# Kernel optimization log

Measured on AMD Instinct MI355X. Metric: run time of the kernel, lower is better.

## Reference

```python
import jax
import jax.numpy as jnp
from jax import lax

D_MODEL = 2048
BATCH = 8
SEQ = 2048
DEPTH = 4
DEC_BATCH = 8
DEC_SEQ = 4096

N_MIXERS = 3
N_MLA_LAYERS = (DEPTH + 2) // N_MIXERS
N_HGRN_LAYERS = (DEPTH + 1) // N_MIXERS
N_FNET_LAYERS = DEPTH // N_MIXERS

MLA_HEADS = 16
Q_LORA_RANK = 512
KV_LORA_RANK = 512
QK_NOPE_DIM = 128
QK_ROPE_DIM = 64
QK_HEAD_DIM = QK_NOPE_DIM + QK_ROPE_DIM
V_HEAD_DIM = 128
ROPE_THETA = 10000.0
Q_BLOCK = 128

HGRN_HEADS = 16
HGRN_KEY_DIM = 128
HGRN_VAL_DIM = D_MODEL // HGRN_HEADS
HGRN_KEY_WIDTH = HGRN_HEADS * HGRN_KEY_DIM
HGRN_CHUNK = 64

FNET_GROUPS = 4
FNET_GROUP_DIM = D_MODEL // FNET_GROUPS

MEM_TOKENS = 256
MEM_HEADS = 4
MEM_HEAD_DIM = 128

D_FF = 4 * D_MODEL
EPS = 1e-6


def rms_norm(x, g):
    xf = x.astype(jnp.float32)
    y = xf * lax.rsqrt(jnp.mean(xf * xf, axis=-1, keepdims=True) + EPS)
    return (y * g.astype(jnp.float32)).astype(x.dtype)


def rope_cos_sin(length, dim):
    inv = 1.0 / (ROPE_THETA ** (jnp.arange(0, dim, 2, dtype=jnp.float32) / dim))
    ang = jnp.arange(length, dtype=jnp.float32)[:, None] * inv[None, :]
    return jnp.cos(ang), jnp.sin(ang)


def apply_rope(x, cos, sin):
    half = x.shape[-1] // 2
    xf = x.astype(jnp.float32)
    x1, x2 = xf[..., :half], xf[..., half:]
    c = cos[None, :, None, :]
    s = sin[None, :, None, :]
    return jnp.concatenate([x1 * c - x2 * s, x1 * s + x2 * c], axis=-1).astype(x.dtype)


def dense_bidirectional_attention(q, k, v, scale):
    B, L, H, Dk = q.shape
    nb = L // Q_BLOCK
    qb = q.reshape(B, nb, Q_BLOCK, H, Dk).transpose(1, 0, 2, 3, 4)

    def one_block(qi):
        s = jnp.einsum('bqhd,bkhd->bhqk', qi, k, preferred_element_type=jnp.float32) * scale
        p = jax.nn.softmax(s, axis=-1)
        return jnp.einsum('bhqk,bkhd->bqhd', p.astype(v.dtype), v)

    o = lax.map(one_block, qb)
    return o.transpose(1, 0, 2, 3, 4).reshape(B, L, H, v.shape[-1])


def mla_mixer(h, w_in, q_a_g, kv_a_g, w_q_b, w_kv_b, q_n_g, k_n_g, w_o):
    B, L, _ = h.shape
    proj = h @ w_in
    q_lat, kv_lat, k_rope = jnp.split(proj, [Q_LORA_RANK, Q_LORA_RANK + KV_LORA_RANK], axis=-1)
    q = (rms_norm(q_lat, q_a_g) @ w_q_b).reshape(B, L, MLA_HEADS, QK_HEAD_DIM)
    kv = (rms_norm(kv_lat, kv_a_g) @ w_kv_b).reshape(B, L, MLA_HEADS, QK_NOPE_DIM + V_HEAD_DIM)
    k_nope, v = jnp.split(kv, [QK_NOPE_DIM], axis=-1)
    k_rope = jnp.broadcast_to(k_rope[:, :, None, :], (B, L, MLA_HEADS, QK_ROPE_DIM))
    k = jnp.concatenate([k_nope, k_rope], axis=-1)
    q = rms_norm(q, q_n_g)
    k = rms_norm(k, k_n_g)
    cos, sin = rope_cos_sin(L, QK_ROPE_DIM)
    q = jnp.concatenate([q[..., :QK_NOPE_DIM], apply_rope(q[..., QK_NOPE_DIM:], cos, sin)], axis=-1)
    k = jnp.concatenate([k[..., :QK_NOPE_DIM], apply_rope(k[..., QK_NOPE_DIM:], cos, sin)], axis=-1)
    o = dense_bidirectional_attention(q, k, v, QK_HEAD_DIM ** -0.5)
    return o.reshape(B, L, MLA_HEADS * V_HEAD_DIM) @ w_o


def chunk_gated_scan(q, k, v, log_f):
    B, L, H, K = q.shape
    V = v.shape[-1]
    C = HGRN_CHUNK
    nc = L // C

    def to_chunks(a):
        return a.reshape(B, nc, C, H, a.shape[-1]).transpose(1, 0, 3, 2, 4)

    mask = jnp.tril(jnp.ones((C, C), dtype=bool))[None, None, :, :, None]

    def step(S, inp):
        qi, ki, vi, gi = inp
        b = jnp.cumsum(gi, axis=2)
        diff = b[:, :, :, None, :] - b[:, :, None, :, :]
        decay = jnp.exp(jnp.where(mask, diff, -jnp.inf))
        att = jnp.einsum('bhtk,bhsk,bhtsk->bhts', qi, ki, decay)
        o_intra = jnp.einsum('bhts,bhsv->bhtv', att, vi)
        o_inter = jnp.einsum('bhtk,bhkv->bhtv', qi * jnp.exp(b), S)
        b_last = b[:, :, -1:, :]
        S_new = jnp.exp(b_last)[:, :, 0, :, None] * S + jnp.einsum('bhsk,bhsv->bhkv', ki * jnp.exp(b_last - b), vi)
        return S_new, o_intra + o_inter

    S0 = jnp.zeros((B, H, K, V), jnp.float32)
    _, o = lax.scan(step, S0, (to_chunks(q), to_chunks(k), to_chunks(v), to_chunks(log_f)))
    return o.transpose(1, 0, 3, 2, 4).reshape(B, L, H, V)


def forget_gate(f_logits, lb):
    z = f_logits.astype(jnp.float32)
    log_f = jnp.logaddexp(jnp.log(lb), jnp.log1p(-lb) + jax.nn.log_sigmoid(z))
    k = (1.0 - lb) * jax.nn.sigmoid(-z)
    return log_f, k


def hgrn2_mixer(h, w_in, lb_fwd, lb_bwd, o_norm_g, w_o):
    B, L, _ = h.shape
    kw = HGRN_KEY_WIDTH
    q, f_fw, f_bw, i_in, g = jnp.split(h @ w_in, [kw, 2 * kw, 3 * kw, 3 * kw + D_MODEL], axis=-1)

    def heads(a):
        return a.reshape(B, L, HGRN_HEADS, -1)

    def flip(a):
        return jnp.flip(a, axis=1)

    q = heads(q.astype(jnp.float32))
    v = heads(i_in.astype(jnp.float32))
    lf_f, k_f = forget_gate(f_fw, lb_fwd)
    lf_b, k_b = forget_gate(f_bw, lb_bwd)
    o_fwd = chunk_gated_scan(q, heads(k_f), v, heads(lf_f))
    o_bwd = flip(chunk_gated_scan(flip(q), flip(heads(k_b)), flip(v), flip(heads(lf_b))))
    o = rms_norm(o_fwd + o_bwd, o_norm_g) * jax.nn.silu(heads(g.astype(jnp.float32)))
    return o.reshape(B, L, D_MODEL).astype(h.dtype) @ w_o


def fourier_mixer(h, w_o):
    B, L, _ = h.shape
    hg = h.astype(jnp.float32).reshape(B, L, FNET_GROUPS, FNET_GROUP_DIM)
    mixed = jnp.fft.fftn(hg, axes=(1, 3), norm='ortho').real
    return mixed.reshape(B, L, D_MODEL).astype(h.dtype) @ w_o


def memory_cross_attention(h, m, w_q, w_kv, q_g, k_g, w_o):
    B, L, _ = h.shape
    M = m.shape[1]
    q = rms_norm((h @ w_q).reshape(B, L, MEM_HEADS, MEM_HEAD_DIM), q_g)
    k, v = jnp.split(m @ w_kv, 2, axis=-1)
    k = rms_norm(k.reshape(B, M, MEM_HEADS, MEM_HEAD_DIM), k_g)
    v = v.reshape(B, M, MEM_HEADS, MEM_HEAD_DIM)
    s = jnp.einsum('bqhd,bkhd->bhqk', q, k, preferred_element_type=jnp.float32) * (MEM_HEAD_DIM ** -0.5)
    p = jax.nn.softmax(s, axis=-1)
    o = jnp.einsum('bhqk,bkhd->bqhd', p.astype(v.dtype), v)
    return o.reshape(B, L, MEM_HEADS * MEM_HEAD_DIM) @ w_o


def squared_relu_mlp(h, w1, w2):
    return jnp.square(jax.nn.relu(h @ w1)) @ w2


def run_trunk(x, mem, p):
    lb_all = jnp.cumsum(jax.nn.softmax(p['hgrn_lb_logits'].astype(jnp.float32), axis=0), axis=0)
    lb_all = lb_all - lb_all[:1]
    for i in range(DEPTH):
        kind = i % N_MIXERS
        j = i // N_MIXERS
        h = rms_norm(x, p['norm_mix_g'][i])
        if kind == 0:
            y = mla_mixer(h, p['mla_w_in'][j], p['mla_q_a_norm_g'][j], p['mla_kv_a_norm_g'][j],
                          p['mla_w_q_b'][j], p['mla_w_kv_b'][j], p['mla_q_norm_g'][j],
                          p['mla_k_norm_g'][j], p['mla_w_o'][j])
        elif kind == 1:
            y = hgrn2_mixer(h, p['hgrn_w_in'][j], lb_all[i, 0], lb_all[i, 1],
                            p['hgrn_o_norm_g'][j], p['hgrn_w_o'][j])
        else:
            y = fourier_mixer(h, p['fnet_w_o'][j])
        x = x + y
        x = x + memory_cross_attention(rms_norm(x, p['norm_xq_g'][i]), rms_norm(mem, p['norm_mem_g'][i]),
                                       p['mem_w_q'][i], p['mem_w_kv'][i], p['mem_q_norm_g'][i],
                                       p['mem_k_norm_g'][i], p['mem_w_o'][i])
        x = x + squared_relu_mlp(rms_norm(x, p['norm_mlp_g'][i]), p['mlp_w1'][i], p['mlp_w2'][i])
    return x


def setup_inputs(seed: int = 0) -> dict:
    key = jax.random.key(seed)
    ks = iter(jax.random.split(key, 48))

    def w(shape):
        return jax.random.normal(next(ks), shape, jnp.float32) * (shape[-2] ** -0.5)

    def gain(shape):
        return 1.0 + 0.02 * jax.random.normal(next(ks), shape, jnp.float32)

    def act(shape):
        return jax.random.normal(next(ks), shape, jnp.float32)

    na, nb, nf = N_MLA_LAYERS, N_HGRN_LAYERS, N_FNET_LAYERS
    return {
        'x_prompt': act((BATCH, SEQ, D_MODEL)),
        'x_sample': act((DEC_BATCH, DEC_SEQ, D_MODEL)),
        'mem_prompt': act((BATCH, MEM_TOKENS, D_MODEL)),
        'mem_sample': act((DEC_BATCH, MEM_TOKENS, D_MODEL)),
        'norm_mix_g': gain((DEPTH, D_MODEL)),
        'mla_w_in': w((na, D_MODEL, Q_LORA_RANK + KV_LORA_RANK + QK_ROPE_DIM)),
        'mla_q_a_norm_g': gain((na, Q_LORA_RANK)),
        'mla_kv_a_norm_g': gain((na, KV_LORA_RANK)),
        'mla_w_q_b': w((na, Q_LORA_RANK, MLA_HEADS * QK_HEAD_DIM)),
        'mla_w_kv_b': w((na, KV_LORA_RANK, MLA_HEADS * (QK_NOPE_DIM + V_HEAD_DIM))),
        'mla_q_norm_g': gain((na, QK_HEAD_DIM)),
        'mla_k_norm_g': gain((na, QK_HEAD_DIM)),
        'mla_w_o': w((na, MLA_HEADS * V_HEAD_DIM, D_MODEL)),
        'hgrn_w_in': w((nb, D_MODEL, 3 * HGRN_KEY_WIDTH + 2 * D_MODEL)),
        'hgrn_lb_logits': jax.random.normal(next(ks), (DEPTH, 2, HGRN_KEY_WIDTH), jnp.float32),
        'hgrn_o_norm_g': gain((nb, HGRN_VAL_DIM)),
        'hgrn_w_o': w((nb, D_MODEL, D_MODEL)),
        'fnet_w_o': w((nf, D_MODEL, D_MODEL)),
# ... rest of the reference not shown
```

## Files before the change

### kernel.hip

```cpp
#include <hip/hip_runtime.h>
#include <cstdio>
#include <cstdint>

#ifndef PHMASK
#define PHMASK 0xFFFFFFFFFFFFFFFFull
#endif
#ifndef REPMASK
#define REPMASK 0x0ull
#endif
#ifndef N_LAUNCH_MODE
#define N_LAUNCH_MODE 0
#endif

#define LAS __attribute__((address_space(3)))
#define GAS __attribute__((address_space(1)))
typedef unsigned short bf16;
typedef short bf16x8 __attribute__((ext_vector_type(8)));
typedef short s16x4 __attribute__((ext_vector_type(4)));
typedef float f32x4 __attribute__((ext_vector_type(4)));
typedef float f32x2 __attribute__((ext_vector_type(2)));
typedef float f32x16 __attribute__((ext_vector_type(16)));
typedef unsigned u32x4 __attribute__((ext_vector_type(4)));
typedef unsigned u32x2 __attribute__((ext_vector_type(2)));

// ... 70 lines not shown
        u.a = A + (size_t)u.pm * 256 * lda * 2; u.b = B + (size_t)u.pn * 256 * ldb * 2; u.ooff = 0; u.aoff = 0; u.roff = 0; return true;
    }
};

template <int RS  , int ACT  > struct EpiBf16 {
    static constexpr bool PERM = true;
    bf16* O; int ldc; const float* rs; int rsw; float cs;
    __device__ __forceinline__ void operator()(const f32x4 (&acc)[2][2][4][2], const Unit& u, int wr, int wc, int fr, int fq) const {
        const int row0 = u.pm * BM + wr * 64 + fr, col0 = u.pn * BM + wc * 32 + 8 * fq;
#pragma unroll
        for (int ai = 0; ai < 2; ++ai)
#pragma unroll
            for (int m = 0; m < 4; ++m) { const int row = row0 + ai * HALF + m * 16; float s = cs;
                if (RS == 1) s *= rs[row];
                if (RS == 2) s *= rsqrtf(rs[2 * row + rsw] * (1.0f / 512.0f) + EPS);
                bf16* rowp = O + u.ooff + (size_t)row * ldc + col0;
#pragma unroll
                for (int bj = 0; bj < 2; ++bj) { f32x4 v0 = acc[ai][bj][m][0] * s, v1 = acc[ai][bj][m][1] * s;
                    if (RS == 4) { const f32x4 c0 = *(const f32x4*)(rs + u.roff + col0 + bj * HALF), c1 = *(const f32x4*)(rs + u.roff + col0 + bj * HALF + 4); v0 = v0 * c0; v1 = v1 * c1; }
                    if (RS == 5) { const f32x4 c0 = *(const f32x4*)(rs + u.roff + col0 + bj * HALF), c1 = *(const f32x4*)(rs + u.roff + col0 + bj * HALF + 4); const float sg = (row & 1) ? -s : s; v0 = v0 + c0 * sg; v1 = v1 + c1 * sg; }
                    if (ACT == 1) {
#pragma unroll
                        for (int j = 0; j < 4; ++j) { const float a = fmaxf(v0[j], 0.f), b = fmaxf(v1[j], 0.f); v0[j] = a * a; v1[j] = b * b; } }
                    u32x4 w; w.x = cvt_pk_bf16(v0[0], v0[1]); w.y = cvt_pk_bf16(v0[2], v0[3]); w.z = cvt_pk_bf16(v1[0], v1[1]); w.w = cvt_pk_bf16(v1[2], v1[3]);
                    *(u32x4*)(rowp + bj * HALF) = w; } }
    }
};
template <bool FINAL> struct EpiResid {
    static constexpr bool PERM = true;
    bf16* Xb; float* ssp; float* out;
// ... 405 lines not shown
    LDS_WAIT(); asm volatile("" ::: "memory");
}
__device__ __forceinline__ void rms_row_to_bf16(const float* __restrict__ xrow, const float* __restrict__ g, bf16* __restrict__ orow, int lane) {
    const f32x4* xr = (const f32x4*)xrow + lane; f32x4 v[8]; float s = 0.f;
#pragma unroll
    for (int j = 0; j < 8; ++j) { v[j] = xr[64 * j]; s += (v[j].x * v[j].x + v[j].y * v[j].y) + (v[j].z * v[j].z + v[j].w * v[j].w); }
    const float r = rsqrtf(wave_sum(s, lane) * (1.f / D) + EPS);
    u32x2* o8 = (u32x2*)orow + lane;
#pragma unroll
    for (int j = 0; j < 8; ++j) { const f32x4 gg = ((const f32x4*)g)[lane + 64 * j]; u32x2 w; w.x = cvt_pk_bf16(v[j].x * r * gg.x, v[j].y * r * gg.y); w.y = cvt_pk_bf16(v[j].z * r * gg.z, v[j].w * r * gg.w); o8[64 * j] = w; }
}

template <int NK>
__device__ __forceinline__ void hgrn_scan_item(const bf16* __restrict__ Zv, int row0, int L, int hh, int dir, int kbase, const float* __restrict__ lbl, bf16* __restrict__ Oo,
                                               LAS unsigned char* lds, const unsigned char* lds_gen, int tid, int lane, int wave) {
    constexpr int NPAIR = NK / 2, NPART = 512 / NPAIR, SPT = 64 / NPART, QROW = NK * 2 + 16, ND0 = NK / 16, NKB = NK / 32;
    LAS unsigned char* QT = lds; LAS unsigned char* KT = lds + 64 * QROW; LAS unsigned char* KTT = lds + 128 * QROW; LAS unsigned char* VL = lds + 53248;
    LAS float* TOT = (LAS float*)(lds + 69632); LAS float* FAC = (LAS float*)(lds + 73728);
    const int kp = tid % NPAIR, part = tid / NPAIR, r32 = lane & 31, hi = lane >> 5, sr = tid >> 4, sc = (tid & 15) * 8;
    const int vst0 = att::v_st(sr, sc), vst1 = att::v_st(32 + sr, sc);
    const int nchunk = L >> 6, zc = hh * 128 + kbase + 2 * kp;
    float lb0, lb1; { const float* lg = lbl + dir * 2048 + zc; const f32x2 l0 = *(const f32x2*)lg, l1 = *(const f32x2*)(lg + 4096), l2 = *(const f32x2*)(lg + 8192), l3 = *(const f32x2*)(lg + 12288);
        { const float mx = fmaxf(fmaxf(l0.x, l1.x), fmaxf(l2.x, l3.x)); const float e0 = __expf(l0.x - mx), e1 = __expf(l1.x - mx), e2 = __expf(l2.x - mx), e3 = __expf(l3.x - mx); lb0 = e1 / (e0 + e1 + e2 + e3); }
        { const float mx = fmaxf(fmaxf(l0.y, l1.y), fmaxf(l2.y, l3.y)); const float e0 = __expf(l0.y - mx), e1 = __expf(l1.y - mx), e2 = __expf(l2.y - mx), e3 = __expf(l3.y - mx); lb1 = e1 / (e0 + e1 + e2 + e3); } }
    f32x16 St[NKB];
#pragma unroll
    for (int i = 0; i < NKB; ++i) St[i] = f32x16{};
    unsigned hq_[SPT], hz_[SPT]; bf16x8 rv0, rv1;
#define HG_POS(n) (dir ? (L - 1 - (n)) : (n))
#define HG_LOAD(ch) do { _Pragma("unroll") for (int i = 0; i < SPT; ++i) { const int n = (ch) * 64 + part * SPT + i; const bf16* zr = Zv + (size_t)(row0 + HG_POS(n)) * 10240 + zc; hq_[i] = *(const unsigned*)zr; hz_[i] = *(const unsigned*)(zr + 2048 + dir * 2048); } \
        rv0 = *(const bf16x8*)(Zv + (size_t)(row0 + HG_POS((ch) * 64 + sr)) * 10240 + 6144 + hh * 128 + sc); rv1 = *(const bf16x8*)(Zv + (size_t)(row0 + HG_POS((ch) * 64 + 32 + sr)) * 10240 + 6144 + hh * 128 + sc); } while (0)
    HG_LOAD(0);
    for (int ch = 0; ch < nchunk; ++ch) {
        float run0[SPT], run1[SPT], kk0[SPT], kk1[SPT]; float a0 = 0.f, a1 = 0.f;
#pragma unroll
        for (int i = 0; i < SPT; ++i) { const float z0 = bflo(hz_[i]), z1 = bfhi(hz_[i]);
            const float s0 = __builtin_amdgcn_rcpf(1.f + __expf(-z0)), s1 = __builtin_amdgcn_rcpf(1.f + __expf(-z1));
            const float f0 = lb0 + (1.f - lb0) * s0, f1 = lb1 + (1.f - lb1) * s1;
            kk0[i] = (1.f - lb0) * (1.f - s0); kk1[i] = (1.f - lb1) * (1.f - s1);
            a0 += __logf(f0); a1 += __logf(f1); run0[i] = a0; run1[i] = a1; }
        *(LAS f32x2*)(TOT + part * NK + 2 * kp) = (f32x2){a0, a1};
        *(LAS bf16x8*)(VL + vst0) = rv0; *(LAS bf16x8*)(VL + vst1) = rv1;
        __syncthreads();
        float base0 = 0.f, base1 = 0.f, rr0 = 0.f, rr1 = 0.f, bl0 = 0.f, bl1 = 0.f;
#pragma unroll
        for (int q = 0; q < NPART; ++q) { const f32x2 t = *(const LAS f32x2*)(TOT + q * NK + 2 * kp); if (q < part) { base0 += t.x; base1 += t.y; } if (q < NPART / 2) { rr0 += t.x; rr1 += t.y; } bl0 += t.x; bl1 += t.y; }
        base0 -= rr0; base1 -= rr1;
        float kt0[SPT], kt1[SPT];
#pragma unroll
        for (int i = 0; i < SPT; ++i) { const float d0 = fminf(fmaxf(base0 + run0[i], -60.f), 60.f), d1 = fminf(fmaxf(base1 + run1[i], -60.f), 60.f);
            kt0[i] = kk0[i] * __expf(-d0); kt1[i] = kk1[i] * __expf(-d1);
            const int st = part * SPT + i;
            *(LAS unsigned*)(QT + st * QROW + kp * 4) = cvt_pk_bf16(bflo(hq_[i]) * __expf(d0), bfhi(hq_[i]) * __expf(d1));
            *(LAS unsigned*)(KT + st * QROW + kp * 4) = cvt_pk_bf16(kt0[i], kt1[i]); }
        if constexpr (SPT == 8) {
            *(LAS u32x4*)(KTT + (2 * kp) * 144 + part * 16) = (u32x4){cvt_pk_bf16(kt0[0], kt0[1]), cvt_pk_bf16(kt0[2], kt0[3]), cvt_pk_bf16(kt0[4], kt0[5]), cvt_pk_bf16(kt0[6], kt0[7])};
            *(LAS u32x4*)(KTT + (2 * kp + 1) * 144 + part * 16) = (u32x4){cvt_pk_bf16(kt1[0], kt1[1]), cvt_pk_bf16(kt1[2], kt1[3]), cvt_pk_bf16(kt1[4], kt1[5]), cvt_pk_bf16(kt1[6], kt1[7])};
        } else {
            *(LAS u32x2*)(KTT + (2 * kp) * 144 + part * 8) = (u32x2){cvt_pk_bf16(kt0[0], kt0[1]), cvt_pk_bf16(kt0[2], kt0[3])};
            *(LAS u32x2*)(KTT + (2 * kp + 1) * 144 + part * 8) = (u32x2){cvt_pk_bf16(kt1[0], kt1[1]), cvt_pk_bf16(kt1[2], kt1[3])};
        }
        if (part == 0) { *(LAS f32x2*)(FAC + 2 * kp) = (f32x2){__expf(rr0), __expf(rr1)}; *(LAS f32x2*)(FAC + NK + 2 * kp) = (f32x2){__expf(bl0), __expf(bl1)}; *(LAS f32x2*)(FAC + 2 * NK + 2 * kp) = (f32x2){__expf(bl0 - rr0), __expf(bl1 - rr1)}; }
        __syncthreads();
        if (ch + 1 < nchunk) HG_LOAD(ch + 1);
        if (wave < 4) {
            const int vb = wave; const int vbase = (int)(uintptr_t)(lds_gen + 53248) + att::v_rd_base(lane) + vb * 512;
            bf16x8 vf[4];
            { const s16x4 l0 = att::tr_read<att::v_rd_off(0, 0, 0)>(vbase), h0 = att::tr_read<att::v_rd_off(0, 0, 1)>(vbase), l1 = att::tr_read<att::v_rd_off(0, 1, 0)>(vbase), h1 = att::tr_read<att::v_rd_off(0, 1, 1)>(vbase);
              const s16x4 l2 = att::tr_read<att::v_rd_off(0, 2, 0)>(vbase), h2 = att::tr_read<att::v_rd_off(0, 2, 1)>(vbase), l3 = att::tr_read<att::v_rd_off(0, 3, 0)>(vbase), h3 = att::tr_read<att::v_rd_off(0, 3, 1)>(vbase);
              asm volatile("s_waitcnt lgkmcnt(0)" ::: "memory"); __builtin_amdgcn_sched_barrier(0);
#define HG_PK(L_, H_) (bf16x8){L_[0], L_[1], L_[2], L_[3], H_[0], H_[1], H_[2], H_[3]}
              vf[0] = HG_PK(l0, h0); vf[1] = HG_PK(l1, h1); vf[2] = HG_PK(l2, h2); vf[3] = HG_PK(l3, h3); }
#define HG_PK4(P_, BASE_, OUT_) do { unsigned a0_ = cvt_pk_bf16(P_[BASE_ + 0], P_[BASE_ + 1]), a1_ = cvt_pk_bf16(P_[BASE_ + 2], P_[BASE_ + 3]); \
    unsigned b0_ = cvt_pk_bf16(P_[BASE_ + 4], P_[BASE_ + 5]), b1_ = cvt_pk_bf16(P_[BASE_ + 6], P_[BASE_ + 7]); \
    auto r0_ = __builtin_amdgcn_permlane32_swap(a0_, b0_, false, false); auto r1_ = __builtin_amdgcn_permlane32_swap(a1_, b1_, false, false); \
    u32x4 w_ = {r0_[0], r1_[0], r0_[1], r1_[1]}; OUT_ = *reinterpret_cast<bf16x8*>(&w_); } while (0)
            f32x16 od0 = f32x16{}, od1 = f32x16{};
            {
                f32x16 p0 = f32x16{};
#pragma unroll
                for (int d0 = 0; d0 < ND0; ++d0) { const int cb = (d0 * 16 + hi * 8) * 2;
                    const bf16x8 a = *(const LAS bf16x8*)(KT + r32 * QROW + cb), b = *(const LAS bf16x8*)(QT + r32 * QROW + cb);
                    p0 = __builtin_amdgcn_mfma_f32_32x32x16_bf16(a, b, p0, 0, 0, 0); }
#pragma unroll
                for (int r = 0; r < 16; ++r) if (att::crow(r, hi) > r32) p0[r] = 0.f;
                bf16x8 pa0, pa1; HG_PK4(p0, 0, pa0); HG_PK4(p0, 8, pa1);
                od0 = __builtin_amdgcn_mfma_f32_32x32x16_bf16(pa0, vf[0], od0, 0, 0, 0); od0 = __builtin_amdgcn_mfma_f32_32x32x16_bf16(pa1, vf[1], od0, 0, 0, 0); }
            {
                f32x16 p0 = f32x16{}, p1 = f32x16{};
#pragma unroll
                for (int d0 = 0; d0 < ND0; ++d0) { const int cb = (d0 * 16 + hi * 8) * 2;
                    const bf16x8 a0_ = *(const LAS bf16x8*)(KT + r32 * QROW + cb), a1_ = *(const LAS bf16x8*)(KT + (32 + r32) * QROW + cb), b = *(const LAS bf16x8*)(QT + (32 + r32) * QROW + cb);
                    p0 = __builtin_amdgcn_mfma_f32_32x32x16_bf16(a0_, b, p0, 0, 0, 0); p1 = __builtin_amdgcn_mfma_f32_32x32x16_bf16(a1_, b, p1, 0, 0, 0); }
#pragma unroll
                for (int r = 0; r < 16; ++r) if (att::crow(r, hi) > r32) p1[r] = 0.f;
                bf16x8 pa0, pa1, pa2, pa3; HG_PK4(p0, 0, pa0); HG_PK4(p0, 8, pa1); HG_PK4(p1, 0, pa2); HG_PK4(p1, 8, pa3);
                od1 = __builtin_amdgcn_mfma_f32_32x32x16_bf16(pa0, vf[0], od1, 0, 0, 0); od1 = __builtin_amdgcn_mfma_f32_32x32x16_bf16(pa1, vf[1], od1, 0, 0, 0);
                od1 = __builtin_amdgcn_mfma_f32_32x32x16_bf16(pa2, vf[2], od1, 0, 0, 0); od1 = __builtin_amdgcn_mfma_f32_32x32x16_bf16(pa3, vf[3], od1, 0, 0, 0); }
#pragma unroll
            for (int kb = 0; kb < NKB; ++kb) {
                float er[16];
#pragma unroll
                for (int m = 0; m < 4; ++m) { const f32x4 e4 = *(const LAS f32x4*)(FAC + 32 * kb + 8 * m + 4 * hi); er[4 * m] = e4[0]; er[4 * m + 1] = e4[1]; er[4 * m + 2] = e4[2]; er[4 * m + 3] = e4[3]; }
#pragma unroll
                for (int s2 = 0; s2 < 2; ++s2) {
                    u32x4 bw;
#pragma unroll
                    for (int j = 0; j < 4; ++j) bw[j] = cvt_pk_bf16(St[kb][8 * s2 + 2 * j] * er[8 * s2 + 2 * j], St[kb][8 * s2 + 2 * j + 1] * er[8 * s2 + 2 * j + 1]);
                    const bf16x8 bfr = *reinterpret_cast<bf16x8*>(&bw);
                    const int ko = (32 * kb + 16 * s2 + 4 * hi) * 2;
                    const u32x2 x0 = *(const LAS u32x2*)(QT + r32 * QROW + ko), x1 = *(const LAS u32x2*)(QT + r32 * QROW + ko + 16);
                    const u32x2 y0 = *(const LAS u32x2*)(QT + (32 + r32) * QROW + ko), y1 = *(const LAS u32x2*)(QT + (32 + r32) * QROW + ko + 16);
                    u32x4 aw0 = {x0[0], x0[1], x1[0], x1[1]}, aw1 = {y0[0], y0[1], y1[0], y1[1]};
                    od0 = __builtin_amdgcn_mfma_f32_32x32x16_bf16(*reinterpret_cast<bf16x8*>(&aw0), bfr, od0, 0, 0, 0);
                    od1 = __builtin_amdgcn_mfma_f32_32x32x16_bf16(*reinterpret_cast<bf16x8*>(&aw1), bfr, od1, 0, 0, 0); } }
#pragma unroll
            for (int r = 0; r < 16; ++r) { const int t = att::crow(r, hi); const int n0 = ch * 64 + t, n1 = n0 + 32;
                Oo[(size_t)(row0 + HG_POS(n0)) * D + hh * 128 + 32 * vb + r32] = (bf16)(cvt_pk_bf16(od0[r], 0.f) & 0xffffu);
                Oo[(size_t)(row0 + HG_POS(n1)) * D + hh * 128 + 32 * vb + r32] = (bf16)(cvt_pk_bf16(od1[r], 0.f) & 0xffffu); }
#pragma unroll
            for (int kb = 0; kb < NKB; ++kb) {
                f32x16 U = f32x16{};
#pragma unroll
                for (int ks = 0; ks < 4; ++ks) { const bf16x8 a = *(const LAS bf16x8*)(KTT + (32 * kb + r32) * 144 + (16 * ks + 8 * hi) * 2); U = __builtin_amdgcn_mfma_f32_32x32x16_bf16(a, vf[ks], U, 0, 0, 0); }
#pragma unroll
                for (int m = 0; m < 4; ++m) { const f32x4 el = *(const LAS f32x4*)(FAC + NK + 32 * kb + 8 * m + 4 * hi), elr = *(const LAS f32x4*)(FAC + 2 * NK + 32 * kb + 8 * m + 4 * hi);
#pragma unroll
                    for (int e = 0; e < 4; ++e) St[kb][4 * m + e] = el[e] * St[kb][4 * m + e] + elr[e] * U[4 * m + e]; } }
#undef HG_PK
#undef HG_PK4
        }
        __syncthreads();
    }
#undef HG_LOAD
#undef HG_POS
}

__device__ __forceinline__ void reduce_rstd(const float* __restrict__ ssp, float* __restrict__ rstd, int i0, int stride) {
    for (int row = i0; row < T; row += stride) { const f32x4* p = (const f32x4*)(ssp + (size_t)row * 32); float s = 0.f;
#pragma unroll
        for (int j = 0; j < 8; ++j) { const f32x4 v = p[j]; s += (v.x + v.y) + (v.z + v.w); }
        rstd[row] = rsqrtf(s * (1.f / D) + EPS); }
}
struct Args { const float* in[28]; float* out; unsigned char* ws; int ph_lo, ph_hi, li, pad; };
constexpr int RING_BYTES = 131072, MISC_OFF = RING_BYTES + 64, LDS_BYTES = 147456;

__host__ __device__ constexpr int n_phases() {
    int n = 1;
    for (int layer = 0; layer < 4; ++layer) {
        n += 1;
        if (layer == 0) n += 1;
        const int kind = layer % 3;
        if (kind == 0) n += 2 + 3 * 3 + 1;
        else if (kind == 1) n += 3 * 3 + 1;
        else n += 5;
        n += 4;
        n += 1 + 4;
    }
    return n;
}
constexpr int NPH = n_phases();

#define H      ((bf16*)X)
#define Xb     ((bf16*)(ws + LO(WS_H)))
#define rstd_  ((float*)(ws + LO(WS_RSTD)))
#define ssp_   ((float*)(ws + LO(WS_SSP)))
#define ropec  ((float*)(ws + LO(WS_ROPE)))
#define ropes  ((float*)(ws + LO(WS_ROPE)) + 4096 * 32)
#define mem_rs ((float*)(ws + LO(WS_MEMRS)))
#define mem_b  ((bf16*)(ws + LO(WS_MEMB)))
#define memkv  ((bf16*)(ws + LO(WS_MEMKV)))
// ... 303 lines not shown
                    const bf16* tp = T1 + (size_t)row0 * D + (size_t)g * 512 * L + (size_t)cp * L; float a = 0.f;
                    for (int j0 = lane * 8; j0 < L / 2; j0 += 512) { const u32x4 v = *(const u32x4*)(tp + j0);
#pragma unroll
                        for (int e = 0; e < 4; ++e) a += bflo(v[e]) - bfhi(v[e]); }
                    a = wave_sum(a, lane);
                    if (lane == 0) H[(size_t)(row0 + L / 2) * D + col] = (bf16)(cvt_pk_bf16((a + xcm[t]) * (L == 4096 ? 6.905339660024878e-4f : 9.765625e-4f), 0.f) & 0xffffu); } }
            PH_END
            PH_BEGIN(14)
            {   pg8::TileOrder S; S.init(H, D, ws + WS_FN_WO, D, 0, T / 256, 8, G, bx);
                pg8::EpiResid<false> E{Xb, ssp_, nullptr};
                pg8::gemm_phase(lds, D, D, D, S, E); }
            PH_END
        }

        {
            PH_BEGIN(15)
            reduce_rstd(ssp_, rstd_, bx * 512 + tid, G * 512);
            PH_END
            PH_BEGIN(16)
            {   pg8::TileOrder S; S.init(Xb, D, (bf16*)(ws + LO(WS_MEM_WQ)) + (size_t)layer * 512 * 2048, D, 0, T / 256, 2, G, bx);
                pg8::EpiBf16<1, 0> E{Qm, 512, rstd_, 0, 1.f};
                pg8::gemm_phase(lds, D, D, D, S, E); }
            PH_END
            PH_BEGIN(17)
            for (int idx = vcu; idx < 768; idx += G) {
                const int hh = idx & 3, rb = idx >> 2; const int s = rb < 64 ? rb / 8 : 8 + (rb - 64) / 16;
                const bf16* kp = memkv + (size_t)(s * 256) * 4096 + layer * 1024 + hh * 128;
                att::attn_unit<128, false>(Qm + (size_t)rb * 256 * 512 + hh * 128, 512, kp, 4096, kp + 512, 4096, Om + (size_t)rb * 256 * 512 + hh * 128, 512, 256,
                                           in_ptr(22) + layer * 128, nullptr, nullptr, 0, 0.08838834764831845f, nullptr, (char*)lds_raw);
            }
            PH_END
            PH_BEGIN(18)
            {   pg8::TileOrder S; S.init(Om, 512, (bf16*)(ws + LO(WS_MEM_WO)) + (size_t)layer * 2048 * 512, 512, 0, T / 256, 8, G, bx);
                pg8::EpiResid<false> E{Xb, ssp_, nullptr};
                pg8::gemm_phase(lds, 512, 512, 512, S, E); }
            PH_END
// ... 50 lines not shown
```

Measured before the change: 21.78 ms.

## Warp-specialize HGRN chunk scan with double-buffered producer/consumer and fuse rstd into mem-q GEMM

The HGRN chunkwise scan is split so waves 4-7 act as producers: they compute gates, cumulative decays and the scaled Q/K/V tiles for the next chunk into one of two LDS buffers. Meanwhile waves 0-3 run the MFMA intra-chunk and state-update math on the current buffer, replacing the serialized compute-then-MFMA loop. Separately, the standalone reduce_rstd phase before the memory cross-attention query GEMM is removed and the row rstd is recomputed in the GEMM epilogue from the partial sums of squares, saving one grid-wide phase and its barrier. This costs more LDS (two buffers, MISC_OFF moved) and redundant per-row reductions in the epilogue.

```diff
diff --git a/kernel.hip b/kernel.hip
--- a/kernel.hip
+++ b/kernel.hip
@@ -108,6 +108,10 @@
             for (int m = 0; m < 4; ++m) { const int row = row0 + ai * HALF + m * 16; float s = cs;
                 if (RS == 1) s *= rs[row];
                 if (RS == 2) s *= rsqrtf(rs[2 * row + rsw] * (1.0f / 512.0f) + EPS);
+                if (RS == 3) { const f32x4* pp = (const f32x4*)(rs + (size_t)row * 32); float t = 0.f;
+#pragma unroll
+                    for (int j = 0; j < 8; ++j) { const f32x4 v = pp[j]; t += (v.x + v.y) + (v.z + v.w); }
+                    s *= rsqrtf(t * (1.f / D) + EPS); }
                 bf16* rowp = O + u.ooff + (size_t)row * ldc + col0;
 #pragma unroll
                 for (int bj = 0; bj < 2; ++bj) { f32x4 v0 = acc[ai][bj][m][0] * s, v1 = acc[ai][bj][m][1] * s;
@@ -543,126 +547,150 @@
 template <int NK>
 __device__ __forceinline__ void hgrn_scan_item(const bf16* __restrict__ Zv, int row0, int L, int hh, int dir, int kbase, const float* __restrict__ lbl, bf16* __restrict__ Oo,
                                                LAS unsigned char* lds, const unsigned char* lds_gen, int tid, int lane, int wave) {
-    constexpr int NPAIR = NK / 2, NPART = 512 / NPAIR, SPT = 64 / NPART, QROW = NK * 2 + 16, ND0 = NK / 16, NKB = NK / 32;
-    LAS unsigned char* QT = lds; LAS unsigned char* KT = lds + 64 * QROW; LAS unsigned char* KTT = lds + 128 * QROW; LAS unsigned char* VL = lds + 53248;
-    LAS float* TOT = (LAS float*)(lds + 69632); LAS float* FAC = (LAS float*)(lds + 73728);
-    const int kp = tid % NPAIR, part = tid / NPAIR, r32 = lane & 31, hi = lane >> 5, sr = tid >> 4, sc = (tid & 15) * 8;
-    const int vst0 = att::v_st(sr, sc), vst1 = att::v_st(32 + sr, sc);
-    const int nchunk = L >> 6, zc = hh * 128 + kbase + 2 * kp;
-    float lb0, lb1; { const float* lg = lbl + dir * 2048 + zc; const f32x2 l0 = *(const f32x2*)lg, l1 = *(const f32x2*)(lg + 4096), l2 = *(const f32x2*)(lg + 8192), l3 = *(const f32x2*)(lg + 12288);
-        { const float mx = fmaxf(fmaxf(l0.x, l1.x), fmaxf(l2.x, l3.x)); const float e0 = __expf(l0.x - mx), e1 = __expf(l1.x - mx), e2 = __expf(l2.x - mx), e3 = __expf(l3.x - mx); lb0 = e1 / (e0 + e1 + e2 + e3); }
-        { const float mx = fmaxf(fmaxf(l0.y, l1.y), fmaxf(l2.y, l3.y)); const float e0 = __expf(l0.y - mx), e1 = __expf(l1.y - mx), e2 = __expf(l2.y - mx), e3 = __expf(l3.y - mx); lb1 = e1 / (e0 + e1 + e2 + e3); } }
-    f32x16 St[NKB];
-#pragma unroll
-    for (int i = 0; i < NKB; ++i) St[i] = f32x16{};
-    unsigned hq_[SPT], hz_[SPT]; bf16x8 rv0, rv1;
+    constexpr int NPAIR = NK / 2, NPART = 256 / NPAIR, SPT = 64 / NPART, QROW = NK * 2 + 16, ND0 = NK / 16, NKB = NK / 32;
+    constexpr int O_KT = 64 * QROW, O_KTT = 128 * QROW, O_VL = 128 * QROW + NK * 144, O_FAC = O_VL + 16384, BUF = O_FAC + 3 * NK * 4;
+    static_assert(2 * BUF + NPART * NK * 4 <= 147328, "HGRN LDS");
+    LAS float* TOT = (LAS float*)(lds + 2 * BUF);
+    const int nchunk = L >> 6;
 #define HG_POS(n) (dir ? (L - 1 - (n)) : (n))
+    if (wave >= 4) {
+        const int ptid = tid - 256, kp = ptid % NPAIR, part = ptid / NPAIR, vr = ptid >> 4, sc = (ptid & 15) * 8;
+        const int zc = hh * 128 + kbase + 2 * kp;
+        float lb0, lb1; { const float* lg = lbl + dir * 2048 + zc; const f32x2 l0 = *(const f32x2*)lg, l1 = *(const f32x2*)(lg + 4096), l2 = *(const f32x2*)(lg + 8192), l3 = *(const f32x2*)(lg + 12288);
+            { const float mx = fmaxf(fmaxf(l0.x, l1.x), fmaxf(l2.x, l3.x)); const float e0 = __expf(l0.x - mx), e1 = __expf(l1.x - mx), e2 = __expf(l2.x - mx), e3 = __expf(l3.x - mx); lb0 = e1 / (e0 + e1 + e2 + e3); }
+            { const float mx = fmaxf(fmaxf(l0.y, l1.y), fmaxf(l2.y, l3.y)); const float e0 = __expf(l0.y - mx), e1 = __expf(l1.y - mx), e2 = __expf(l2.y - mx), e3 = __expf(l3.y - mx); lb1 = e1 / (e0 + e1 + e2 + e3); } }
+        int vst[4];
+#pragma unroll
+        for (int i = 0; i < 4; ++i) vst[i] = att::v_st(vr + 16 * i, sc);
+        unsigned hq_[SPT], hz_[SPT]; bf16x8 rv[4];
 #define HG_LOAD(ch) do { _Pragma("unroll") for (int i = 0; i < SPT; ++i) { const int n = (ch) * 64 + part * SPT + i; const bf16* zr = Zv + (size_t)(row0 + HG_POS(n)) * 10240 + zc; hq_[i] = *(const unsigned*)zr; hz_[i] = *(const unsigned*)(zr + 2048 + dir * 2048); } \
-        rv0 = *(const bf16x8*)(Zv + (size_t)(row0 + HG_POS((ch) * 64 + sr)) * 10240 + 6144 + hh * 128 + sc); rv1 = *(const bf16x8*)(Zv + (size_t)(row0 + HG_POS((ch) * 64 + 32 + sr)) * 10240 + 6144 + hh * 128 + sc); } while (0)
-    HG_LOAD(0);
-    for (int ch = 0; ch < nchunk; ++ch) {
-        float run0[SPT], run1[SPT], kk0[SPT], kk1[SPT]; float a0 = 0.f, a1 = 0.f;
-#pragma unroll
-        for (int i = 0; i < SPT; ++i) { const float z0 = bflo(hz_[i]), z1 = bfhi(hz_[i]);
-            const float s0 = __builtin_amdgcn_rcpf(1.f + __expf(-z0)), s1 = __builtin_amdgcn_rcpf(1.f + __expf(-z1));
-            const float f0 = lb0 + (1.f - lb0) * s0, f1 = lb1 + (1.f - lb1) * s1;
-            kk0[i] = (1.f - lb0) * (1.f - s0); kk1[i] = (1.f - lb1) * (1.f - s1);
-            a0 += __logf(f0); a1 += __logf(f1); run0[i] = a0; run1[i] = a1; }
-        *(LAS f32x2*)(TOT + part * NK + 2 * kp) = (f32x2){a0, a1};
-        *(LAS bf16x8*)(VL + vst0) = rv0; *(LAS bf16x8*)(VL + vst1) = rv1;
-        __syncthreads();
-        float base0 = 0.f, base1 = 0.f, rr0 = 0.f, rr1 = 0.f, bl0 = 0.f, bl1 = 0.f;
-#pragma unroll
-        for (int q = 0; q < NPART; ++q) { const f32x2 t = *(const LAS f32x2*)(TOT + q * NK + 2 * kp); if (q < part) { base0 += t.x; base1 += t.y; } if (q < NPART / 2) { rr0 += t.x; rr1 += t.y; } bl0 += t.x; bl1 += t.y; }
-        base0 -= rr0; base1 -= rr1;
-        float kt0[SPT], kt1[SPT];
-#pragma unroll
-        for (int i = 0; i < SPT; ++i) { const float d0 = fminf(fmaxf(base0 + run0[i], -60.f), 60.f), d1 = fminf(fmaxf(base1 + run1[i], -60.f), 60.f);
-            kt0[i] = kk0[i] * __expf(-d0); kt1[i] = kk1[i] * __expf(-d1);
-            const int st = part * SPT + i;
-            *(LAS unsigned*)(QT + st * QROW + kp * 4) = cvt_pk_bf16(bflo(hq_[i]) * __expf(d0), bfhi(hq_[i]) * __expf(d1));
-            *(LAS unsigned*)(KT + st * QROW + kp * 4) = cvt_pk_bf16(kt0[i], kt1[i]); }
-        if constexpr (SPT == 8) {
-            *(LAS u32x4*)(KTT + (2 * kp) * 144 + part * 16) = (u32x4){cvt_pk_bf16(kt0[0], kt0[1]), cvt_pk_bf16(kt0[2], kt0[3]), cvt_pk_bf16(kt0[4], kt0[5]), cvt_pk_bf16(kt0[6], kt0[7])};
-            *(LAS u32x4*)(KTT + (2 * kp + 1) * 144 + part * 16) = (u32x4){cvt_pk_bf16(kt1[0], kt1[1]), cvt_pk_bf16(kt1[2], kt1[3]), cvt_pk_bf16(kt1[4], kt1[5]), cvt_pk_bf16(kt1[6], kt1[7])};
-        } else {
-            *(LAS u32x2*)(KTT + (2 * kp) * 144 + part * 8) = (u32x2){cvt_pk_bf16(kt0[0], kt0[1]), cvt_pk_bf16(kt0[2], kt0[3])};
-            *(LAS u32x2*)(KTT + (2 * kp + 1) * 144 + part * 8) = (u32x2){cvt_pk_bf16(kt1[0], kt1[1]), cvt_pk_bf16(kt1[2], kt1[3])};
+        _Pragma("unroll") for (int i = 0; i < 4; ++i) rv[i] = *(const bf16x8*)(Zv + (size_t)(row0 + HG_POS((ch) * 64 + vr + 16 * i)) * 10240 + 6144 + hh * 128 + sc); } while (0)
+        HG_LOAD(0);
+        for (int s = -1; s < nchunk; ++s) {
+            const bool work = s + 1 < nchunk; LAS unsigned char* B = lds + ((s + 1) & 1) * BUF;
+            float run0[SPT], run1[SPT], kk0[SPT], kk1[SPT]; unsigned qraw[SPT];
+            if (work) {
+                float a0 = 0.f, a1 = 0.f;
+#pragma unroll
+                for (int i = 0; i < SPT; ++i) { const float z0 = bflo(hz_[i]), z1 = bfhi(hz_[i]);
+                    const float s0 = __builtin_amdgcn_rcpf(1.f + __expf(-z0)), s1 = __builtin_amdgcn_rcpf(1.f + __expf(-z1));
+                    const float f0 = lb0 + (1.f - lb0) * s0, f1 = lb1 + (1.f - lb1) * s1;
+                    kk0[i] = (1.f - lb0) * (1.f - s0); kk1[i] = (1.f - lb1) * (1.f - s1);
+                    a0 += __logf(f0); a1 += __logf(f1); run0[i] = a0; run1[i] = a1; qraw[i] = hq_[i]; }
+                *(LAS f32x2*)(TOT + part * NK + 2 * kp) = (f32x2){a0, a1};
+#pragma unroll
+                for (int i = 0; i < 4; ++i) *(LAS bf16x8*)(B + O_VL + vst[i]) = rv[i];
+            }
+            __syncthreads();
+            if (work) {
+                float base0 = 0.f, base1 = 0.f, rr0 = 0.f, rr1 = 0.f, bl0 = 0.f, bl1 = 0.f;
+#pragma unroll
+                for (int q = 0; q < NPART; ++q) { const f32x2 t = *(const LAS f32x2*)(TOT + q * NK + 2 * kp); if (q < part) { base0 += t.x; base1 += t.y; } if (q < NPART / 2) { rr0 += t.x; rr1 += t.y; } bl0 += t.x; bl1 += t.y; }
+                base0 -= rr0; base1 -= rr1;
+                unsigned kw0[SPT / 2], kw1[SPT / 2];
+#pragma unroll
+                for (int i = 0; i < SPT; i += 2) {
+                    const float d00 = fminf(fmaxf(base0 + run0[i], -60.f), 60.f), d01 = fminf(fmaxf(base1 + run1[i], -60.f), 60.f);
+                    const float d10 = fminf(fmaxf(base0 + run0[i + 1], -60.f), 60.f), d11 = fminf(fmaxf(base1 + run1[i + 1], -60.f), 60.f);
+                    const float ka0 = kk0[i] * __expf(-d00), ka1 = kk1[i] * __expf(-d01), kb0 = kk0[i + 1] * __expf(-d10), kb1 = kk1[i + 1] * __expf(-d11);
+                    const int st = part * SPT + i;
+                    *(LAS unsigned*)(B + st * QROW + kp * 4) = cvt_pk_bf16(bflo(qraw[i]) * __expf(d00), bfhi(qraw[i]) * __expf(d01));
+                    *(LAS unsigned*)(B + (st + 1) * QROW + kp * 4) = cvt_pk_bf16(bflo(qraw[i + 1]) * __expf(d10), bfhi(qraw[i + 1]) * __expf(d11));
+                    *(LAS unsigned*)(B + O_KT + st * QROW + kp * 4) = cvt_pk_bf16(ka0, ka1);
+                    *(LAS unsigned*)(B + O_KT + (st + 1) * QROW + kp * 4) = cvt_pk_bf16(kb0, kb1);
+                    kw0[i >> 1] = cvt_pk_bf16(ka0, kb0); kw1[i >> 1] = cvt_pk_bf16(ka1, kb1); }
+#pragma unroll
+                for (int i = 0; i < SPT / 8; ++i) {
+                    *(LAS u32x4*)(B + O_KTT + (2 * kp) * 144 + part * SPT * 2 + 16 * i) = (u32x4){kw0[4 * i], kw0[4 * i + 1], kw0[4 * i + 2], kw0[4 * i + 3]};
+                    *(LAS u32x4*)(B + O_KTT + (2 * kp + 1) * 144 + part * SPT * 2 + 16 * i) = (u32x4){kw1[4 * i], kw1[4 * i + 1], kw1[4 * i + 2], kw1[4 * i + 3]}; }
+                if (part == 0) { LAS float* FAC = (LAS float*)(B + O_FAC);
+                    *(LAS f32x2*)(FAC + 2 * kp) = (f32x2){__expf(rr0), __expf(rr1)}; *(LAS f32x2*)(FAC + NK + 2 * kp) = (f32x2){__expf(bl0), __expf(bl1)}; *(LAS f32x2*)(FAC + 2 * NK + 2 * kp) = (f32x2){__expf(bl0 - rr0), __expf(bl1 - rr1)}; }
+                if (s + 2 < nchunk) HG_LOAD(s + 2);
+            }
+            __syncthreads();
         }
-        if (part == 0) { *(LAS f32x2*)(FAC + 2 * kp) = (f32x2){__expf(rr0), __expf(rr1)}; *(LAS f32x2*)(FAC + NK + 2 * kp) = (f32x2){__expf(bl0), __expf(bl1)}; *(LAS f32x2*)(FAC + 2 * NK + 2 * kp) = (f32x2){__expf(bl0 - rr0), __expf(bl1 - rr1)}; }
-        __syncthreads();
-        if (ch + 1 < nchunk) HG_LOAD(ch + 1);
-        if (wave < 4) {
-            const int vb = wave; const int vbase = (int)(uintptr_t)(lds_gen + 53248) + att::v_rd_base(lane) + vb * 512;
-            bf16x8 vf[4];
-            { const s16x4 l0 = att::tr_read<att::v_rd_off(0, 0, 0)>(vbase), h0 = att::tr_read<att::v_rd_off(0, 0, 1)>(vbase), l1 = att::tr_read<att::v_rd_off(0, 1, 0)>(vbase), h1 = att::tr_read<att::v_rd_off(0, 1, 1)>(vbase);
-              const s16x4 l2 = att::tr_read<att::v_rd_off(0, 2, 0)>(vbase), h2 = att::tr_read<att::v_rd_off(0, 2, 1)>(vbase), l3 = att::tr_read<att::v_rd_off(0, 3, 0)>(vbase), h3 = att::tr_read<att::v_rd_off(0, 3, 1)>(vbase);
-              asm volatile("s_waitcnt lgkmcnt(0)" ::: "memory"); __builtin_amdgcn_sched_barrier(0);
+#undef HG_LOAD
+    } else {
+        const int vb = wave, r32 = lane & 31, hi = lane >> 5;
+        f32x16 St[NKB];
+#pragma unroll
+        for (int i = 0; i < NKB; ++i) St[i] = f32x16{};
 #define HG_PK(L_, H_) (bf16x8){L_[0], L_[1], L_[2], L_[3], H_[0], H_[1], H_[2], H_[3]}
-              vf[0] = HG_PK(l0, h0); vf[1] = HG_PK(l1, h1); vf[2] = HG_PK(l2, h2); vf[3] = HG_PK(l3, h3); }
 #define HG_PK4(P_, BASE_, OUT_) do { unsigned a0_ = cvt_pk_bf16(P_[BASE_ + 0], P_[BASE_ + 1]), a1_ = cvt_pk_bf16(P_[BASE_ + 2], P_[BASE_ + 3]); \
     unsigned b0_ = cvt_pk_bf16(P_[BASE_ + 4], P_[BASE_ + 5]), b1_ = cvt_pk_bf16(P_[BASE_ + 6], P_[BASE_ + 7]); \
     auto r0_ = __builtin_amdgcn_permlane32_swap(a0_, b0_, false, false); auto r1_ = __builtin_amdgcn_permlane32_swap(a1_, b1_, false, false); \
     u32x4 w_ = {r0_[0], r1_[0], r0_[1], r1_[1]}; OUT_ = *reinterpret_cast<bf16x8*>(&w_); } while (0)
-            f32x16 od0 = f32x16{}, od1 = f32x16{};
-            {
-                f32x16 p0 = f32x16{};
-#pragma unroll
-                for (int d0 = 0; d0 < ND0; ++d0) { const int cb = (d0 * 16 + hi * 8) * 2;
-                    const bf16x8 a = *(const LAS bf16x8*)(KT + r32 * QROW + cb), b = *(const LAS bf16x8*)(QT + r32 * QROW + cb);
-                    p0 = __builtin_amdgcn_mfma_f32_32x32x16_bf16(a, b, p0, 0, 0, 0); }
-#pragma unroll
-                for (int r = 0; r < 16; ++r) if (att::crow(r, hi) > r32) p0[r] = 0.f;
-                bf16x8 pa0, pa1; HG_PK4(p0, 0, pa0); HG_PK4(p0, 8, pa1);
-                od0 = __builtin_amdgcn_mfma_f32_32x32x16_bf16(pa0, vf[0], od0, 0, 0, 0); od0 = __builtin_amdgcn_mfma_f32_32x32x16_bf16(pa1, vf[1], od0, 0, 0, 0); }
-            {
-                f32x16 p0 = f32x16{}, p1 = f32x16{};
-#pragma unroll
-                for (int d0 = 0; d0 < ND0; ++d0) { const int cb = (d0 * 16 + hi * 8) * 2;
-                    const bf16x8 a0_ = *(const LAS bf16x8*)(KT + r32 * QROW + cb), a1_ = *(const LAS bf16x8*)(KT + (32 + r32) * QROW + cb), b = *(const LAS bf16x8*)(QT + (32 + r32) * QROW + cb);
-                    p0 = __builtin_amdgcn_mfma_f32_32x32x16_bf16(a0_, b, p0, 0, 0, 0); p1 = __builtin_amdgcn_mfma_f32_32x32x16_bf16(a1_, b, p1, 0, 0, 0); }
-#pragma unroll
-                for (int r = 0; r < 16; ++r) if (att::crow(r, hi) > r32) p1[r] = 0.f;
-                bf16x8 pa0, pa1, pa2, pa3; HG_PK4(p0, 0, pa0); HG_PK4(p0, 8, pa1); HG_PK4(p1, 0, pa2); HG_PK4(p1, 8, pa3);
-                od1 = __builtin_amdgcn_mfma_f32_32x32x16_bf16(pa0, vf[0], od1, 0, 0, 0); od1 = __builtin_amdgcn_mfma_f32_32x32x16_bf16(pa1, vf[1], od1, 0, 0, 0);
-                od1 = __builtin_amdgcn_mfma_f32_32x32x16_bf16(pa2, vf[2], od1, 0, 0, 0); od1 = __builtin_amdgcn_mfma_f32_32x32x16_bf16(pa3, vf[3], od1, 0, 0, 0); }
-#pragma unroll
-            for (int kb = 0; kb < NKB; ++kb) {
-                float er[16];
-#pragma unroll
-                for (int m = 0; m < 4; ++m) { const f32x4 e4 = *(const LAS f32x4*)(FAC + 32 * kb + 8 * m + 4 * hi); er[4 * m] = e4[0]; er[4 * m + 1] = e4[1]; er[4 * m + 2] = e4[2]; er[4 * m + 3] = e4[3]; }
-#pragma unroll
-                for (int s2 = 0; s2 < 2; ++s2) {
-                    u32x4 bw;
-#pragma unroll
-                    for (int j = 0; j < 4; ++j) bw[j] = cvt_pk_bf16(St[kb][8 * s2 + 2 * j] * er[8 * s2 + 2 * j], St[kb][8 * s2 + 2 * j + 1] * er[8 * s2 + 2 * j + 1]);
-                    const bf16x8 bfr = *reinterpret_cast<bf16x8*>(&bw);
-                    const int ko = (32 * kb + 16 * s2 + 4 * hi) * 2;
-                    const u32x2 x0 = *(const LAS u32x2*)(QT + r32 * QROW + ko), x1 = *(const LAS u32x2*)(QT + r32 * QROW + ko + 16);
-                    const u32x2 y0 = *(const LAS u32x2*)(QT + (32 + r32) * QROW + ko), y1 = *(const LAS u32x2*)(QT + (32 + r32) * QROW + ko + 16);
-                    u32x4 aw0 = {x0[0], x0[1], x1[0], x1[1]}, aw1 = {y0[0], y0[1], y1[0], y1[1]};
-                    od0 = __builtin_amdgcn_mfma_f32_32x32x16_bf16(*reinterpret_cast<bf16x8*>(&aw0), bfr, od0, 0, 0, 0);
-                    od1 = __builtin_amdgcn_mfma_f32_32x32x16_bf16(*reinterpret_cast<bf16x8*>(&aw1), bfr, od1, 0, 0, 0); } }
-#pragma unroll
-            for (int r = 0; r < 16; ++r) { const int t = att::crow(r, hi); const int n0 = ch * 64 + t, n1 = n0 + 32;
-                Oo[(size_t)(row0 + HG_POS(n0)) * D + hh * 128 + 32 * vb + r32] = (bf16)(cvt_pk_bf16(od0[r], 0.f) & 0xffffu);
-                Oo[(size_t)(row0 + HG_POS(n1)) * D + hh * 128 + 32 * vb + r32] = (bf16)(cvt_pk_bf16(od1[r], 0.f) & 0xffffu); }
-#pragma unroll
-            for (int kb = 0; kb < NKB; ++kb) {
-                f32x16 U = f32x16{};
-#pragma unroll
-                for (int ks = 0; ks < 4; ++ks) { const bf16x8 a = *(const LAS bf16x8*)(KTT + (32 * kb + r32) * 144 + (16 * ks + 8 * hi) * 2); U = __builtin_amdgcn_mfma_f32_32x32x16_bf16(a, vf[ks], U, 0, 0, 0); }
-#pragma unroll
-                for (int m = 0; m < 4; ++m) { const f32x4 el = *(const LAS f32x4*)(FAC + NK + 32 * kb + 8 * m + 4 * hi), elr = *(const LAS f32x4*)(FAC + 2 * NK + 32 * kb + 8 * m + 4 * hi);
-#pragma unroll
-                    for (int e = 0; e < 4; ++e) St[kb][4 * m + e] = el[e] * St[kb][4 * m + e] + elr[e] * U[4 * m + e]; } }
+        for (int s = -1; s < nchunk; ++s) {
+            LAS unsigned char* QT = lds + (s & 1) * BUF; LAS unsigned char* KT = QT + O_KT; LAS unsigned char* KTT = QT + O_KTT; LAS float* FAC = (LAS float*)(QT + O_FAC);
+            bf16x8 vf[4]; f32x16 od0 = f32x16{}, od1 = f32x16{};
+            if (s >= 0) {
+                const int vbase = (int)(uintptr_t)(lds_gen + (s & 1) * BUF + O_VL) + att::v_rd_base(lane) + vb * 512;
+                { const s16x4 l0 = att::tr_read<att::v_rd_off(0, 0, 0)>(vbase), h0 = att::tr_read<att::v_rd_off(0, 0, 1)>(vbase), l1 = att::tr_read<att::v_rd_off(0, 1, 0)>(vbase), h1 = att::tr_read<att::v_rd_off(0, 1, 1)>(vbase);
+                  const s16x4 l2 = att::tr_read<att::v_rd_off(0, 2, 0)>(vbase), h2 = att::tr_read<att::v_rd_off(0, 2, 1)>(vbase), l3 = att::tr_read<att::v_rd_off(0, 3, 0)>(vbase), h3 = att::tr_read<att::v_rd_off(0, 3, 1)>(vbase);
+                  asm volatile("s_waitcnt lgkmcnt(0)" ::: "memory"); __builtin_amdgcn_sched_barrier(0);
+                  vf[0] = HG_PK(l0, h0); vf[1] = HG_PK(l1, h1); vf[2] = HG_PK(l2, h2); vf[3] = HG_PK(l3, h3); }
+                {
+                    f32x16 p0 = f32x16{};
+#pragma unroll
+                    for (int d0 = 0; d0 < ND0; ++d0) { const int cb = (d0 * 16 + hi * 8) * 2;
+                        const bf16x8 a = *(const LAS bf16x8*)(KT + r32 * QROW + cb), b = *(const LAS bf16x8*)(QT + r32 * QROW + cb);
+                        p0 = __builtin_amdgcn_mfma_f32_32x32x16_bf16(a, b, p0, 0, 0, 0); }
+#pragma unroll
+                    for (int r = 0; r < 16; ++r) if (att::crow(r, hi) > r32) p0[r] = 0.f;
+                    bf16x8 pa0, pa1; HG_PK4(p0, 0, pa0); HG_PK4(p0, 8, pa1);
+                    od0 = __builtin_amdgcn_mfma_f32_32x32x16_bf16(pa0, vf[0], od0, 0, 0, 0); od0 = __builtin_amdgcn_mfma_f32_32x32x16_bf16(pa1, vf[1], od0, 0, 0, 0); }
+                {
+                    f32x16 p0 = f32x16{}, p1 = f32x16{};
+#pragma unroll
+                    for (int d0 = 0; d0 < ND0; ++d0) { const int cb = (d0 * 16 + hi * 8) * 2;
+                        const bf16x8 a0_ = *(const LAS bf16x8*)(KT + r32 * QROW + cb), a1_ = *(const LAS bf16x8*)(KT + (32 + r32) * QROW + cb), b = *(const LAS bf16x8*)(QT + (32 + r32) * QROW + cb);
+                        p0 = __builtin_amdgcn_mfma_f32_32x32x16_bf16(a0_, b, p0, 0, 0, 0); p1 = __builtin_amdgcn_mfma_f32_32x32x16_bf16(a1_, b, p1, 0, 0, 0); }
+#pragma unroll
+                    for (int r = 0; r < 16; ++r) if (att::crow(r, hi) > r32) p1[r] = 0.f;
+                    bf16x8 pa0, pa1, pa2, pa3; HG_PK4(p0, 0, pa0); HG_PK4(p0, 8, pa1); HG_PK4(p1, 0, pa2); HG_PK4(p1, 8, pa3);
+                    od1 = __builtin_amdgcn_mfma_f32_32x32x16_bf16(pa0, vf[0], od1, 0, 0, 0); od1 = __builtin_amdgcn_mfma_f32_32x32x16_bf16(pa1, vf[1], od1, 0, 0, 0);
+                    od1 = __builtin_amdgcn_mfma_f32_32x32x16_bf16(pa2, vf[2], od1, 0, 0, 0); od1 = __builtin_amdgcn_mfma_f32_32x32x16_bf16(pa3, vf[3], od1, 0, 0, 0); }
+            }
+            __syncthreads();
+            if (s >= 0) {
+#pragma unroll
+                for (int kb = 0; kb < NKB; ++kb) {
+                    float er[16];
+#pragma unroll
+                    for (int m = 0; m < 4; ++m) { const f32x4 e4 = *(const LAS f32x4*)(FAC + 32 * kb + 8 * m + 4 * hi); er[4 * m] = e4[0]; er[4 * m + 1] = e4[1]; er[4 * m + 2] = e4[2]; er[4 * m + 3] = e4[3]; }
+#pragma unroll
+                    for (int s2 = 0; s2 < 2; ++s2) {
+                        u32x4 bw;
+#pragma unroll
+                        for (int j = 0; j < 4; ++j) bw[j] = cvt_pk_bf16(St[kb][8 * s2 + 2 * j] * er[8 * s2 + 2 * j], St[kb][8 * s2 + 2 * j + 1] * er[8 * s2 + 2 * j + 1]);
+                        const bf16x8 bfr = *reinterpret_cast<bf16x8*>(&bw);
+                        const int ko = (32 * kb + 16 * s2 + 4 * hi) * 2;
+                        const u32x2 x0 = *(const LAS u32x2*)(QT + r32 * QROW + ko), x1 = *(const LAS u32x2*)(QT + r32 * QROW + ko + 16);
+                        const u32x2 y0 = *(const LAS u32x2*)(QT + (32 + r32) * QROW + ko), y1 = *(const LAS u32x2*)(QT + (32 + r32) * QROW + ko + 16);
+                        u32x4 aw0 = {x0[0], x0[1], x1[0], x1[1]}, aw1 = {y0[0], y0[1], y1[0], y1[1]};
+                        od0 = __builtin_amdgcn_mfma_f32_32x32x16_bf16(*reinterpret_cast<bf16x8*>(&aw0), bfr, od0, 0, 0, 0);
+                        od1 = __builtin_amdgcn_mfma_f32_32x32x16_bf16(*reinterpret_cast<bf16x8*>(&aw1), bfr, od1, 0, 0, 0); } }
+#pragma unroll
+                for (int r = 0; r < 16; ++r) { const int t = att::crow(r, hi); const int n0 = s * 64 + t, n1 = n0 + 32;
+                    Oo[(size_t)(row0 + HG_POS(n0)) * D + hh * 128 + 32 * vb + r32] = (bf16)(cvt_pk_bf16(od0[r], 0.f) & 0xffffu);
+                    Oo[(size_t)(row0 + HG_POS(n1)) * D + hh * 128 + 32 * vb + r32] = (bf16)(cvt_pk_bf16(od1[r], 0.f) & 0xffffu); }
+#pragma unroll
+                for (int kb = 0; kb < NKB; ++kb) {
+                    f32x16 U = f32x16{};
+#pragma unroll
+                    for (int ks = 0; ks < 4; ++ks) { const bf16x8 a = *(const LAS bf16x8*)(KTT + (32 * kb + r32) * 144 + (16 * ks + 8 * hi) * 2); U = __builtin_amdgcn_mfma_f32_32x32x16_bf16(a, vf[ks], U, 0, 0, 0); }
+#pragma unroll
+                    for (int m = 0; m < 4; ++m) { const f32x4 el = *(const LAS f32x4*)(FAC + NK + 32 * kb + 8 * m + 4 * hi), elr = *(const LAS f32x4*)(FAC + 2 * NK + 32 * kb + 8 * m + 4 * hi);
+#pragma unroll
+                        for (int e = 0; e < 4; ++e) St[kb][4 * m + e] = el[e] * St[kb][4 * m + e] + elr[e] * U[4 * m + e]; } }
+            }
+            __syncthreads();
+        }
 #undef HG_PK
 #undef HG_PK4
-        }
-        __syncthreads();
-    }
-#undef HG_LOAD
+    }
 #undef HG_POS
+    __syncthreads();
 }
 
 __device__ __forceinline__ void reduce_rstd(const float* __restrict__ ssp, float* __restrict__ rstd, int i0, int stride) {
@@ -672,7 +700,7 @@
         rstd[row] = rsqrtf(s * (1.f / D) + EPS); }
 }
 struct Args { const float* in[28]; float* out; unsigned char* ws; int ph_lo, ph_hi, li, pad; };
-constexpr int RING_BYTES = 131072, MISC_OFF = RING_BYTES + 64, LDS_BYTES = 147456;
+constexpr int RING_BYTES = 131072, LDS_BYTES = 147456, MISC_OFF = LDS_BYTES - 128;
 
 __host__ __device__ constexpr int n_phases() {
     int n = 1;
@@ -683,7 +711,7 @@
         if (kind == 0) n += 2 + 3 * 3 + 1;
         else if (kind == 1) n += 3 * 3 + 1;
         else n += 5;
-        n += 4;
+        n += 3;
         n += 1 + 4;
     }
     return n;
@@ -1017,12 +1045,9 @@
         }
 
         {
-            PH_BEGIN(15)
-            reduce_rstd(ssp_, rstd_, bx * 512 + tid, G * 512);
-            PH_END
             PH_BEGIN(16)
             {   pg8::TileOrder S; S.init(Xb, D, (bf16*)(ws + LO(WS_MEM_WQ)) + (size_t)layer * 512 * 2048, D, 0, T / 256, 2, G, bx);
-                pg8::EpiBf16<1, 0> E{Qm, 512, rstd_, 0, 1.f};
+                pg8::EpiBf16<3, 0> E{Qm, 512, ssp_, 0, 1.f};
                 pg8::gemm_phase(lds, D, D, D, S, E); }
             PH_END
             PH_BEGIN(17)
```

Result: no change. 21.67 ms (-0.5%).
